# Performance work log

Hardware: AMD Instinct MI355X
Metric: run time of the kernel (lower is better)

The kernel has to match this reference:

```python
import jax, jax.numpy as jnp
from jax import lax

D_MODEL = 1024
BATCH = 8
SEQ = 2048
DEPTH = 2

MIX_WIDTH = D_MODEL // 2
N_BRANCH = 3
A_HEAD_DIM = 64
A_HEADS = MIX_WIDTH // A_HEAD_DIM
A_WIDTH = A_HEADS * A_HEAD_DIM
A_RANK_W = 64
A_RANK_A = 64
A_RANK_G = 128
A_GN_EPS = 64e-5
B_KEY_DIM = 128
B_VAL_DIM = 128
B_HEADS = MIX_WIDTH // B_VAL_DIM
B_WIDTH = B_HEADS * B_VAL_DIM
B_CHUNK = 64
C_HEAD_DIM = 64
C_HEADS = MIX_WIDTH // C_HEAD_DIM
C_KV_HEADS = 2
C_WIDTH = C_HEADS * C_HEAD_DIM
IDX_HEADS = 4
IDX_DIM = C_HEAD_DIM
TOPK_MAX = 256
Q_BLOCK = 128
ROPE_THETA = 10000.0
D_FF = 2816
CONV_WIDTH = 3
NORM_EPS = 1e-6

A_COLS = 3 * A_WIDTH + A_RANK_W + A_RANK_A + A_RANK_G
B_COLS = 4 * B_WIDTH
C_COLS = C_WIDTH + 2 * C_KV_HEADS * C_HEAD_DIM + IDX_HEADS * IDX_DIM + IDX_DIM + IDX_HEADS
GATE_COLS = N_BRANCH * D_MODEL
IN_COLS = A_COLS + B_COLS + C_COLS + GATE_COLS


F32 = jnp.float32


def _split(t, sizes):
    out, start = [], 0
    for s in sizes:
        out.append(t[..., start:start + s])
        start += s
    return out


def rms_norm(x, g):
    xf = x.astype(F32)
    y = xf * lax.rsqrt(jnp.mean(xf * xf, axis=-1, keepdims=True) + NORM_EPS)
    return (y * g.astype(F32)).astype(x.dtype)


def token_shift(p):
    return jnp.pad(p, ((0, 0), (1, 0), (0, 0)))[:, :-1]


def rope_tables(seq, dim):
    half = dim // 2
    inv_freq = ROPE_THETA ** (-jnp.arange(half, dtype=F32) * (2.0 / dim))
    ang = jnp.arange(seq, dtype=F32)[:, None] * inv_freq[None, :]
    return jnp.cos(ang), jnp.sin(ang)


def apply_rope(t, cos, sin):
    half = t.shape[-1] // 2
    tf = t.astype(F32)
    t1, t2 = tf[..., :half], tf[..., half:]
    c, s = cos[None, :, None, :], sin[None, :, None, :]
    return jnp.concatenate([t1 * c - t2 * s, t2 * c + t1 * s], axis=-1).astype(t.dtype)


def rwkv7_scan(r, w, k, v, a, b):
    bsz, _, heads, n = r.shape

    def step(state, inp):
        r_t, w_t, k_t, v_t, a_t, b_t = inp
        sa = jnp.einsum('bhij,bhj->bhi', state, a_t)
        state = (state * w_t[:, :, None, :] + sa[..., None] * b_t[:, :, None, :]
                 + v_t[..., None] * k_t[:, :, None, :])
        return state, jnp.einsum('bhij,bhj->bhi', state, r_t)

    xs = tuple(jnp.moveaxis(t, 1, 0) for t in (r, w, k, v, a, b))
    _, ys = lax.scan(step, jnp.zeros((bsz, heads, n, n), F32), xs)
    return jnp.moveaxis(ys, 0, 1)


def rwkv7_branch(p, mu, w0, w_up, a0, a_up, g_up, k_k, k_a, r_k, gn_g, gn_b):
    bsz, seq, _ = p.shape
    p = p + (token_shift(p) - p) * mu
    r, k, v, wd, ad, gd = _split(p, (A_WIDTH, A_WIDTH, A_WIDTH, A_RANK_W, A_RANK_A, A_RANK_G))
    w_log = -jax.nn.softplus(-(w0 + jnp.tanh(wd) @ w_up).astype(F32)) - 0.5
    decay = jnp.exp(-jnp.exp(w_log))
    a = jax.nn.sigmoid((a0 + ad @ a_up).astype(F32))
    g = jax.nn.sigmoid(gd) @ g_up

    def hd(t):
        return t.astype(F32).reshape(bsz, seq, A_HEADS, A_HEAD_DIM)

    kk = hd(k * k_k)
    kk = kk * lax.rsqrt(jnp.maximum(jnp.sum(kk * kk, axis=-1, keepdims=True), 1e-24))
    k_mod = hd(k.astype(F32) * (1.0 + (a - 1.0) * k_a.astype(F32)))
    r_h, v_h, a_h = hd(r), hd(v), hd(a)
    y = rwkv7_scan(r_h, hd(decay), k_mod, v_h, -kk, kk * a_h)
    mean = jnp.mean(y, axis=-1, keepdims=True)
    var = jnp.mean(jnp.square(y - mean), axis=-1, keepdims=True)
    y = ((y - mean) * lax.rsqrt(var + A_GN_EPS)).reshape(bsz, seq, A_WIDTH)
    y = y * gn_g.astype(F32) + gn_b.astype(F32)
    bonus = jnp.sum(r_h * k_mod * r_k.astype(F32), axis=-1, keepdims=True) * v_h
    y = y + bonus.reshape(bsz, seq, A_WIDTH)
    return (y * g.astype(F32)).astype(p.dtype)


def hgrn2_chunk_step(state, inp):
    q, k, g, v = inp
    b = jnp.cumsum(g, axis=2)
    causal = jnp.tril(jnp.ones((B_CHUNK, B_CHUNK), dtype=bool))
    diff = b[:, :, :, None, :] - b[:, :, None, :, :]
    decay = jnp.exp(jnp.where(causal[:, :, None], diff, -jnp.inf))
    scores = jnp.einsum('bhtd,bhsd,bhtsd->bhts', q, k, decay)
    o = (jnp.einsum('bhts,bhsv->bhtv', scores, v)
         + jnp.einsum('bhtd,bhdv->bhtv', q * jnp.exp(b), state))
    b_end = b[:, :, -1:, :]
    state = (state * jnp.exp(b_end)[:, :, 0, :, None]
             + jnp.einsum('bhsd,bhsv->bhdv', k * jnp.exp(b_end - b), v))
    return state, o


def hgrn2_branch(p, lb, gn_g):
    bsz, seq, _ = p.shape
    q, f, i, g = _split(p, (B_WIDTH, B_WIDTH, B_WIDTH, B_WIDTH))
    f = f.astype(F32)
    lb = lb.astype(F32)
    log_f = jnp.logaddexp(jnp.log(lb), jnp.log1p(-lb) + jax.nn.log_sigmoid(f))
    k_in = (1.0 - lb) * jax.nn.sigmoid(-f)
    n_chunk = seq // B_CHUNK

    def chunks(t, d):
        return t.astype(F32).reshape(bsz, n_chunk, B_CHUNK, B_HEADS, d).transpose(1, 0, 3, 2, 4)

    s0 = jnp.zeros((bsz, B_HEADS, B_KEY_DIM, B_VAL_DIM), F32)
    _, o = lax.scan(hgrn2_chunk_step, s0,
                    (chunks(q, B_KEY_DIM), chunks(k_in, B_KEY_DIM),
                     chunks(log_f, B_KEY_DIM), chunks(i, B_VAL_DIM)))
    o = o.transpose(1, 0, 3, 2, 4).reshape(bsz, seq, B_HEADS, B_VAL_DIM)
    o = o * lax.rsqrt(jnp.mean(o * o, axis=-1, keepdims=True) + NORM_EPS)
    o = o.reshape(bsz, seq, B_WIDTH) * gn_g.astype(F32) * jax.nn.silu(g.astype(F32))
    return o.astype(p.dtype)


def dsa_branch(p, cos, sin):
    bsz, seq, _ = p.shape
    kv_w = C_KV_HEADS * C_HEAD_DIM
    q, k, v, qi, ki, wi = _split(p, (C_WIDTH, kv_w, kv_w, IDX_HEADS * IDX_DIM, IDX_DIM, IDX_HEADS))
    q = apply_rope(q.reshape(bsz, seq, C_HEADS, C_HEAD_DIM), cos, sin)
    k = apply_rope(k.reshape(bsz, seq, C_KV_HEADS, C_HEAD_DIM), cos, sin)
    v = v.reshape(bsz, seq, C_KV_HEADS, C_HEAD_DIM)
    qi = apply_rope(qi.reshape(bsz, seq, IDX_HEADS, IDX_DIM), cos, sin)
    ki = apply_rope(ki[:, :, None, :], cos, sin)[:, :, 0, :].astype(F32)
    wi = wi.astype(F32) * (IDX_HEADS ** -0.5) * (IDX_DIM ** -0.5)
    n_blk = seq // Q_BLOCK
    k_sel = min(TOPK_MAX, seq // 4)
    group = C_HEADS // C_KV_HEADS
    s_pos = jnp.arange(seq)

    def blockify(t):
        return jnp.moveaxis(t.reshape(bsz, n_blk, Q_BLOCK, *t.shape[2:]), 1, 0)

    def attend(args):
        qb, qib, wib, t0 = args
        t_pos = t0 + jnp.arange(Q_BLOCK)
        causal = s_pos[None, :] <= t_pos[:, None]
        dots = jnp.einsum('bqhd,bsd->bqhs', qib.astype(F32), ki)
        score = jnp.einsum('bqhs,bqh->bqs', jax.nn.relu(dots), wib)
        score = jnp.where(causal[None], score, -jnp.inf)
        _, idx = lax.top_k(score, k_sel)
        kg = jax.vmap(lambda kb, ib: kb[ib])(k, idx)
        vg = jax.vmap(lambda vb, ib: vb[ib])(v, idx)
        valid = idx <= t_pos[None, :, None]
        qg = qb.reshape(bsz, Q_BLOCK, C_KV_HEADS, group, C_HEAD_DIM)
        logits = jnp.einsum('bqcgd,bqkcd->bqcgk', qg, kg).astype(F32) * (C_HEAD_DIM ** -0.5)
        logits = jnp.where(valid[:, :, None, None, :], logits, -jnp.inf)
        prob = jax.nn.softmax(logits, axis=-1).astype(vg.dtype)
        out = jnp.einsum('bqcgk,bqkcd->bqcgd', prob, vg)
        return out.reshape(bsz, Q_BLOCK, C_WIDTH)

    outs = lax.map(attend, (blockify(q), blockify(qi), blockify(wi),
                            jnp.arange(n_blk, dtype=jnp.int32) * Q_BLOCK))
    return jnp.moveaxis(outs, 0, 1).reshape(bsz, seq, C_WIDTH).astype(p.dtype)


def conv_glu(h, w_up, conv_w, conv_b, w_down):
    seq = h.shape[1]
    up = h @ w_up
    up_pad = jnp.pad(up, ((0, 0), (CONV_WIDTH - 1, 0), (0, 0)))
    c = conv_b
    for j in range(CONV_WIDTH):
        c = c + conv_w[j] * up_pad[:, j:j + seq]
    gate, val = _split(c, (D_FF, D_FF))
    return (jax.nn.silu(gate) * val) @ w_down


def setup_inputs(seed: int = 0) -> dict:
    key = jax.random.key(seed)
    ks = iter(jax.random.split(key, 32))

    def nrm(shape, scale):
        return jax.random.normal(next(ks), shape, F32) * scale

    def uni(shape, lo, hi):
        return jax.random.uniform(next(ks), shape, F32, lo, hi)

    f2 = 2 * D_FF
    return {
        'x': nrm((BATCH, SEQ, D_MODEL), 1.0),
        'norm_mix_g': 1.0 + nrm((DEPTH, D_MODEL), 0.02),
        'w_in': nrm((DEPTH, D_MODEL, IN_COLS), D_MODEL ** -0.5),
        'a_mu': uni((DEPTH, A_COLS), 0.0, 1.0),
        'a_w0': uni((DEPTH, A_WIDTH), -5.0, 0.0),
        'a_w_up': nrm((DEPTH, A_RANK_W, A_WIDTH), 0.5 * A_RANK_W ** -0.5),
        'a_a0': nrm((DEPTH, A_WIDTH), 0.5),
        'a_a_up': nrm((DEPTH, A_RANK_A, A_WIDTH), 0.5 * A_RANK_A ** -0.5),
        'a_g_up': nrm((DEPTH, A_RANK_G, A_WIDTH), A_RANK_G ** -0.5),
        'a_k_k': 0.85 + nrm((DEPTH, A_WIDTH), 0.05),
        'a_k_a': 1.0 + nrm((DEPTH, A_WIDTH), 0.05),
        'a_r_k': nrm((DEPTH, A_HEADS, A_HEAD_DIM), 0.1),
        'a_gn_g': 1.0 + nrm((DEPTH, A_WIDTH), 0.02),
        'a_gn_b': nrm((DEPTH, A_WIDTH), 0.02),
        'b_lb_logits': nrm((DEPTH, B_HEADS * B_KEY_DIM), 1.0),
        'b_gn_g': 1.0 + nrm((DEPTH, B_WIDTH), 0.02),
        'w_branch': nrm((DEPTH, N_BRANCH, MIX_WIDTH, D_MODEL), MIX_WIDTH ** -0.5),
        'w_o': nrm((DEPTH, D_MODEL, D_MODEL), D_MODEL ** -0.5),
        'norm_ffn_g': 1.0 + nrm((DEPTH, D_MODEL), 0.02),
        'w_up': nrm((DEPTH, D_MODEL, f2), D_MODEL ** -0.5),
        'conv_w': nrm((DEPTH, CONV_WIDTH, f2), CONV_WIDTH ** -0.5),
        'conv_b': nrm((DEPTH, f2), 0.02),
        'w_down': nrm((DEPTH, D_FF, D_MODEL), D_FF ** -0.5),
        'norm_final_g': 1.0 + nrm((D_MODEL,), 0.02),
    }


def reference(x, norm_mix_g, w_in, a_mu, a_w0, a_w_up, a_a0, a_a_up, a_g_up, a_k_k, a_k_a,
              a_r_k, a_gn_g, a_gn_b, b_lb_logits, b_gn_g, w_branch, w_o, norm_ffn_g,
              w_up, conv_w, conv_b, w_down, norm_final_g):
    bsz, seq, _ = x.shape
    cos, sin = rope_tables(seq, C_HEAD_DIM)
    lb_cum = jnp.cumsum(jax.nn.softmax(b_lb_logits.astype(F32), axis=0), axis=0)
    lower_bounds = lb_cum - lb_cum[0]
    h = x
    for layer in range(DEPTH):
        u = rms_norm(h, norm_mix_g[layer])
        p = u @ w_in[layer]
        p_a, p_b, p_c, p_gate = _split(p, (A_COLS, B_COLS, C_COLS, GATE_COLS))
        y_a = rwkv7_branch(p_a, a_mu[layer], a_w0[layer], a_w_up[layer], a_a0[layer],
                           a_a_up[layer], a_g_up[layer], a_k_k[layer], a_k_a[layer],
                           a_r_k[layer], a_gn_g[layer], a_gn_b[layer])
        y_b = hgrn2_branch(p_b, lower_bounds[layer], b_gn_g[layer])
        y_c = dsa_branch(p_c, cos, sin)
        ys = jnp.stack([y_a, y_b, y_c], axis=2)
        branch = jnp.einsum('bsnc,ncd->bsnd', ys, w_branch[layer])
# ... rest of the reference not shown
```

## Files before the change

### kernel.hip

```cpp
#include <hip/hip_runtime.h>
#include <hip/hip_cooperative_groups.h>
#include <cstdio>
#include <cstdint>
namespace cg = cooperative_groups;

#ifndef PHMASK
#define PHMASK 2047
#endif
#ifndef REPMASK
#define REPMASK 0
#endif
#ifndef PROBE_DOUBLE
#define PROBE_DOUBLE 0
#endif
#ifndef PROBE_SCAN2
#define PROBE_SCAN2 0
#endif
#ifndef TKMASK
#define TKMASK 7
#endif
#ifndef MK_SINGLE
#define MK_SINGLE 1
#endif

#define LAS __attribute__((address_space(3)))
typedef unsigned short bf16_t;
typedef short bf16x8 __attribute__((ext_vector_type(8)));
typedef float f32x4 __attribute__((ext_vector_type(4)));
typedef float f32x2 __attribute__((ext_vector_type(2)));
typedef unsigned u32x4 __attribute__((ext_vector_type(4)));
typedef unsigned u32x2 __attribute__((ext_vector_type(2)));

constexpr int T_TOK = 16384, SEQ = 2048, DM = 1024;
constexpr int LDP = 6208;
constexpr int COL_PA = 1024, COL_PB = 2816, COL_PC = 4864;
constexpr int COL_YA = 1024, COL_MRG = 1536, COL_G = 2816, COL_YB = 3840, COL_YC = 4864, COL_ACT = 1024;
constexpr int C_Q = 4864, C_K = 5376, C_QI = 5632, C_KI = 5888, C_WI = 5952;
constexpr int IN_COLS = 8004, DFF = 2816, F2 = 5632;
constexpr size_t WS_WIN = 0, WS_WG = 10485760, WS_WBR = 16777216, WS_WO = 19922944, WS_WUP = 22020096, WS_WDN = 33554432;
constexpr size_t WS_P = 39321600, WS_HALO = 242745344, WS_VT = WS_HALO, WS_ROPE = 265814016, WS_BAR = 266338304, WS_BND = WS_HALO + 4194304, WS_SCAL = WS_HALO + 8388608;
constexpr int LDS_BYTES = 153600;
constexpr int SCS = 2052;
constexpr int MASK_OFF = 16 * SCS * 4;

struct Args { const float* in[24]; float* out; unsigned char* ws; int ph_lo, ph_hi; };

__device__ __forceinline__ unsigned f2bf(float f) { unsigned u = __builtin_bit_cast(unsigned, f); return (u + 0x7fffu + ((u >> 16) & 1u)) >> 16; }
__device__ __forceinline__ unsigned pk2(float lo, float hi) { return f2bf(lo) | (f2bf(hi) << 16); }
__device__ __forceinline__ float bf2f(bf16_t b) { return __builtin_bit_cast(float, (unsigned)b << 16); }
__device__ __forceinline__ float bflo(unsigned w) { return __builtin_bit_cast(float, w << 16); }
__device__ __forceinline__ float bfhi(unsigned w) { return __builtin_bit_cast(float, w & 0xffff0000u); }
__device__ __forceinline__ float wave_sum(float v) {
#pragma unroll
    for (int o = 1; o < 64; o <<= 1) v += __shfl_xor(v, o);
    return v;
}
__device__ __forceinline__ int wave_sum_i(int v) {
#pragma unroll
    for (int o = 1; o < 64; o <<= 1) v += __shfl_xor(v, o);
    return v;
}
template <int CTRL> __device__ __forceinline__ float dpp_mov(float x) {
    return __builtin_bit_cast(float, __builtin_amdgcn_update_dpp(0, __builtin_bit_cast(int, x), CTRL, 0xF, 0xF, true));
}
__device__ __forceinline__ float red8(float x) { x += dpp_mov<0xB1>(x); x += dpp_mov<0x4E>(x); x += dpp_mov<0x141>(x); return x; }
__device__ __forceinline__ float red16(float x) { x = red8(x); x += dpp_mov<0x140>(x); return x; }
__device__ __forceinline__ float sigmoidf_(float x) { return 1.f / (1.f + __expf(-x)); }

namespace pg8 {
constexpr int BM = 256, BK = 64, HALF = 128, HTB = HALF * BK * 2, NXCD = 8, WGM = 8;
__device__ __forceinline__ int lds_byte(int r, int c) { const int st = (r >> 4) * 2 + (c >> 5), rr = r & 15, cc = c & 31, ob = rr * 64 + cc * 2; return st * 1024 + (ob ^ (((ob >> 9) & 1) << 5)); }
__device__ __forceinline__ void stage_rc(int b, int& R, int& C) { const int st = b / 1024, sb = b % 1024, swz = sb ^ (((sb >> 9) & 1) << 5); R = (st >> 1) * 16 + swz / 64; C = (st & 1) * 32 + (swz % 64) / 2; }
__device__ __forceinline__ int perm32(int rho) { const int n = rho >> 4, i = rho & 15; return 8 * (i >> 2) + 4 * n + (i & 3); }
// ... 42 lines not shown
#pragma unroll
    for (int a = 0; a < 2; ++a)
#pragma unroll
        for (int b = 0; b < 2; ++b)
#pragma unroll
            for (int m = 0; m < 4; ++m)
#pragma unroll
                for (int n = 0; n < 2; ++n) acc[a][b][m][n] = (f32x4){0.f, 0.f, 0.f, 0.f};
    bf16x8 At[4][2], B0[2][2], B1[2][2];
    const char* cA = (const char*)g.A + (size_t)cur.pm * tstepA; const char* cB = (const char*)g.Bt + (size_t)cur.pn * tstepB;
    PG8_STAGE(PG8_SB(0, 0), cB, voffB); PG8_STAGE(PG8_SB(0, 1), cB + hstepB, voffB); PG8_STAGE(PG8_SA(0, 0), cA, voffA); PG8_STAGE(PG8_SA(0, 1), cA + hstepA, voffA);
    if (wr == 1) PG8_BAR;
    PG8_WAIT_V(2); PG8_BAR;
    PG8_STAGE(PG8_SB(1, 0), cB + kstep, voffB); PG8_STAGE(PG8_SA(1, 0), cA + kstep, voffA); PG8_STAGE(PG8_SB(1, 1), cB + hstepB + kstep, voffB);
    PG8_WAIT_V(6); PG8_BAR;
    for (;;) {
        const bool has_next = S.next(ui + 1, nxt);
        const char* nA = has_next ? (const char*)g.A + (size_t)nxt.pm * tstepA : cA; const char* nB = has_next ? (const char*)g.Bt + (size_t)nxt.pn * tstepB : cB;
        for (int t = 0; t < nt; t += 2) {
            const bool last = (t == nt - 2);
            const char* a1 = cA + (size_t)(t + 1) * kstep;
            const char* a2 = last ? nA : cA + (size_t)(t + 2) * kstep; const char* b2 = last ? nB : cB + (size_t)(t + 2) * kstep;
            const char* a3 = a2 + kstep; const char* b3 = b2 + kstep;
            PG8_LDB(B0, 0, 0); PG8_LDB(B1, 0, 1); PG8_SCHED; PG8_LDA(At, 0, 0); PG8_STAGE(PG8_SA(1, 1), a1 + hstepA, voffA);
            PG8_WAIT_V(8); PG8_WAIT_L(0); PG8_BAR; PG8_MMA(0, 0, At, B0); PG8_MMA(0, 1, At, B1); PG8_BAR; PG8_SCHED;
            PG8_LDA(At, 0, 1); PG8_STAGE(PG8_SB(0, 0), b2, voffB); PG8_STAGE(PG8_SB(0, 1), b2 + hstepB, voffB); PG8_STAGE(PG8_SA(0, 0), a2, voffA);
            PG8_WAIT_V(8); PG8_WAIT_L(0); PG8_BAR; PG8_MMA(1, 0, At, B0); PG8_MMA(1, 1, At, B1); PG8_BAR; PG8_SCHED;
            PG8_LDB(B0, 1, 0); PG8_LDB(B1, 1, 1); PG8_SCHED; PG8_LDA(At, 1, 0); PG8_STAGE(PG8_SA(0, 1), a2 + hstepA, voffA);
            PG8_WAIT_V(8); PG8_WAIT_L(0); PG8_BAR; PG8_MMA(0, 0, At, B0); PG8_MMA(0, 1, At, B1); PG8_BAR; PG8_SCHED;
            PG8_LDA(At, 1, 1); PG8_STAGE(PG8_SB(1, 0), b3, voffB); PG8_STAGE(PG8_SB(1, 1), b3 + hstepB, voffB); PG8_STAGE(PG8_SA(1, 0), a3, voffA);
            PG8_WAIT_V(8); PG8_WAIT_L(0); PG8_BAR; PG8_MMA(1, 0, At, B0); PG8_MMA(1, 1, At, B1); PG8_BAR; PG8_SCHED;
        }
        if constexpr (ALIGN_EPI) { if (wr == 0) PG8_BAR; }
        E(acc, cur, wr, wc, fr, fq);
        if (!has_next) break;
#pragma unroll
        for (int a = 0; a < 2; ++a)
#pragma unroll
            for (int b = 0; b < 2; ++b)
#pragma unroll
                for (int m = 0; m < 4; ++m)
#pragma unroll
                    for (int n = 0; n < 2; ++n) acc[a][b][m][n] = (f32x4){0.f, 0.f, 0.f, 0.f};
        cur = nxt; cA = nA; cB = nB; ++ui;
        if constexpr (ALIGN_EPI) { if (wr == 1) PG8_BAR; }
    }
    PG8_WAIT_V(0);
    if constexpr (!ALIGN_EPI) { if (wr == 0) PG8_BAR; }
    PG8_BAR;
#undef PG8_SA
#undef PG8_SB
#undef PG8_STAGE
#undef PG8_LDA
#undef PG8_LDB
#undef PG8_MMA
#undef PG8_WAIT_V
#undef PG8_WAIT_L
#undef PG8_BAR
#undef PG8_SCHED
}

typedef f32x4 AccT[2][2][4][2];

struct EpiInProj {
    bf16_t* P; bf16_t* VT; const float* rope; bf16_t* BND;
    __device__ __forceinline__ void operator()(AccT& acc, const Unit& u, int wr, int wc, int fr, int fq) const {
        const int row0 = u.pm * BM + wr * 64 + fr, colb = u.pn * BM + wc * 32 + 8 * fq;
#pragma unroll
        for (int ai = 0; ai < 2; ++ai)
#pragma unroll
            for (int m = 0; m < 4; ++m) {
                const int row = row0 + ai * HALF + m * 16, t = row & (SEQ - 1);
                bf16_t* rowp = P + (size_t)row * LDP + COL_PA;
#pragma unroll
                for (int bj = 0; bj < 2; ++bj) {
                    const int c = colb + bj * HALF;
                    f32x4 v0 = acc[ai][bj][m][0], v1 = acc[ai][bj][m][1];
                    if (u.pn >= 15) {
                        const int cl = c - 3840;
                        if (cl < 640 || (cl >= 768 && cl < 1088)) {
                            const float* cs = rope + ((size_t)t * 32 + ((cl & 63) >> 1)) * 2;
                            const f32x4 r0 = *(const f32x4*)cs, r1 = *(const f32x4*)(cs + 4);
                            f32x4 o0, o1;
                            o0[0] = v0[0] * r0[0] - v0[1] * r0[1]; o0[1] = v0[1] * r0[0] + v0[0] * r0[1];
                            o0[2] = v0[2] * r0[2] - v0[3] * r0[3]; o0[3] = v0[3] * r0[2] + v0[2] * r0[3];
                            o1[0] = v1[0] * r1[0] - v1[1] * r1[1]; o1[1] = v1[1] * r1[0] + v1[0] * r1[1];
                            o1[2] = v1[2] * r1[2] - v1[3] * r1[3]; o1[3] = v1[3] * r1[2] + v1[2] * r1[3];
                            v0 = o0; v1 = o1;
                        }
                    }
                    u32x4 w; w.x = cvt_pk_bf16(v0[0], v0[1]); w.y = cvt_pk_bf16(v0[2], v0[3]); w.z = cvt_pk_bf16(v1[0], v1[1]); w.w = cvt_pk_bf16(v1[2], v1[3]);
                    *(u32x4*)(rowp + c) = w;
                    if (u.pn < 7 && fr == 15) *(u32x4*)(BND + (size_t)(row >> 4) * 1792 + c) = w;
                    if (u.pn == 17 && bj == 1) {
                        const int cv = c - 3840 - 640, b = row >> 11;
                        bf16_t* vt = VT + ((size_t)(b * 2 + (cv >> 6)) * 64 + (cv & 63)) * SEQ + t;
                        vt[0 * SEQ] = (bf16_t)(w.x & 0xffffu); vt[1 * SEQ] = (bf16_t)(w.x >> 16);
                        vt[2 * SEQ] = (bf16_t)(w.y & 0xffffu); vt[3 * SEQ] = (bf16_t)(w.y >> 16);
                        vt[4 * SEQ] = (bf16_t)(w.z & 0xffffu); vt[5 * SEQ] = (bf16_t)(w.z >> 16);
                        vt[6 * SEQ] = (bf16_t)(w.w & 0xffffu); vt[7 * SEQ] = (bf16_t)(w.w >> 16);
                    }
                }
            }
    }
};
struct EpiGate {
    bf16_t* P;
    __device__ __forceinline__ void operator()(AccT& acc, const Unit& u, int wr, int wc, int fr, int fq) const {
        const int row0 = u.pm * BM + wr * 64 + fr, colb = u.pn * BM + wc * 32 + 8 * fq;
#pragma unroll
        for (int ai = 0; ai < 2; ++ai)
#pragma unroll
            for (int m = 0; m < 4; ++m) {
                bf16_t* rowp = P + (size_t)(row0 + ai * HALF + m * 16) * LDP + COL_G + colb;
#pragma unroll
                for (int bj = 0; bj < 2; ++bj) {
                    const f32x4 v0 = acc[ai][bj][m][0], v1 = acc[ai][bj][m][1];
                    u32x4 w; w.x = cvt_pk_bf16(sigmoidf_(v0[0]), sigmoidf_(v0[1])); w.y = cvt_pk_bf16(sigmoidf_(v0[2]), sigmoidf_(v0[3]));
                    w.z = cvt_pk_bf16(sigmoidf_(v1[0]), sigmoidf_(v1[1])); w.w = cvt_pk_bf16(sigmoidf_(v1[2]), sigmoidf_(v1[3]));
                    *(u32x4*)(rowp + bj * HALF) = w;
                }
            }
    }
};
struct EpiMergeAcc {
    bf16_t* P; int first;
    __device__ __forceinline__ void operator()(AccT& acc, const Unit& u, int wr, int wc, int fr, int fq) const {
        const int row0 = u.pm * BM + wr * 64 + fr, colb = u.pn * BM + wc * 32 + 8 * fq;
#pragma unroll
        for (int ai = 0; ai < 2; ++ai)
#pragma unroll
            for (int m = 0; m < 4; ++m) {
                bf16_t* rowb = P + (size_t)(row0 + ai * HALF + m * 16) * LDP + colb;
#pragma unroll
                for (int bj = 0; bj < 2; ++bj) {
                    const f32x4 v0 = acc[ai][bj][m][0], v1 = acc[ai][bj][m][1];
                    const u32x4 gq = *(const u32x4*)(rowb + COL_G + bj * HALF);
                    u32x4 mq = (u32x4){0u, 0u, 0u, 0u};
                    if (!first) mq = *(const u32x4*)(rowb + COL_MRG + bj * HALF);
                    const unsigned ga = gq.x, gb = gq.y, gc = gq.z, gd = gq.w;
                    const unsigned ma = mq.x, mb = mq.y, mc = mq.z, md = mq.w;
                    u32x4 w;
                    w.x = cvt_pk_bf16(bflo(ma) + bflo(ga) * v0[0], bfhi(ma) + bfhi(ga) * v0[1]);
                    w.y = cvt_pk_bf16(bflo(mb) + bflo(gb) * v0[2], bfhi(mb) + bfhi(gb) * v0[3]);
                    w.z = cvt_pk_bf16(bflo(mc) + bflo(gc) * v1[0], bfhi(mc) + bfhi(gc) * v1[1]);
                    w.w = cvt_pk_bf16(bflo(md) + bflo(gd) * v1[2], bfhi(md) + bfhi(gd) * v1[3]);
                    *(u32x4*)(rowb + COL_MRG + bj * HALF) = w;
                }
            }
    }
};
struct EpiResid {
    const float* base; float* out;
    __device__ __forceinline__ void operator()(AccT& acc, const Unit& u, int wr, int wc, int fr, int fq) const {
        const int row0 = u.pm * BM + wr * 64 + fr, colb = u.pn * BM + wc * 32 + 8 * fq;
#pragma unroll
        for (int ai = 0; ai < 2; ++ai)
#pragma unroll
            for (int m = 0; m < 4; ++m) {
                const size_t off = (size_t)(row0 + ai * HALF + m * 16) * DM + colb;
#pragma unroll
                for (int bj = 0; bj < 2; ++bj) {
                    const f32x4 b0 = *(const f32x4*)(base + off + bj * HALF), b1 = *(const f32x4*)(base + off + bj * HALF + 4);
                    *(f32x4*)(out + off + bj * HALF) = b0 + acc[ai][bj][m][0];
                    *(f32x4*)(out + off + bj * HALF + 4) = b1 + acc[ai][bj][m][1];
                }
            }
    }
};
struct EpiUp {
    bf16_t* P; float* HALO; const float* cw; const float* cb; LAS float* CW;
    __device__ __forceinline__ void operator()(AccT& acc, const Unit& u, int wr, int wc, int fr_in, int fq_in) const {
        int fr = fr_in, fq = fq_in;
        asm volatile("" : "+v"(fr), "+v"(fq));
        const int row0 = u.pm * BM + wr * 64 + fr;
        const int jb = u.pn * 128 + wc * 32 + 8 * fq;
        {
            const int tl = (wr * 4 + wc) * 64 + fq * 16 + fr;
#pragma unroll
            for (int it = 0; it < 2; ++it) { const int k = tl + 512 * it, p = k >> 8, col = k & 255, co = (col >> 7) * DFF + u.pn * 128 + (col & 127);
                CW[k] = (p < 3) ? cw[p * F2 + co] : cb[co]; }
            asm volatile("s_waitcnt lgkmcnt(0)" ::: "memory"); __builtin_amdgcn_s_barrier(); asm volatile("" ::: "memory");
        }
#pragma unroll
        for (int ai = 0; ai < 2; ++ai) {
            const int s = u.pm * 4 + ai * 2 + wr;
#pragma unroll
            for (int bj = 0; bj < 2; ++bj)
#pragma unroll
                for (int n = 0; n < 2; ++n) {
                    const int colp = u.pn * BM + bj * HALF + wc * 32 + 8 * fq + 4 * n;
                    if (fr < 2) *(f32x4*)(HALO + (size_t)(s * 4 + fr) * F2 + colp) = acc[ai][bj][0][n];
                    if (fr >= 14) *(f32x4*)(HALO + (size_t)(s * 4 + fr - 12) * F2 + colp) = acc[ai][bj][3][n];
                }
        }
#pragma unroll
        for (int ai = 0; ai < 2; ++ai)
#pragma unroll
            for (int m = 0; m < 4; ++m) {
                const int row = row0 + ai * HALF + m * 16;
#pragma unroll
                for (int n = 0; n < 2; ++n) {
                    f32x4 cv[2];
// ... 70 lines not shown
    }
}
__device__ __forceinline__ void rms_pass(const Ctx& X, const float* src, const float* g, bf16_t* obf, float* of32) {
    const int gw = X.bid * 8 + X.wave, NGW = X.G * 8, lane = X.lane;
    const f32x4* gr = (const f32x4*)g + lane;
    f32x4 gg[4];
#pragma unroll
    for (int j = 0; j < 4; ++j) gg[j] = gr[64 * j];
#pragma unroll 1
    for (int m = gw; m < T_TOK; m += 4 * NGW) {
        f32x4 v[4][4]; float ss[4]; int mr[4];
#pragma unroll
        for (int r = 0; r < 4; ++r) { mr[r] = m + r * NGW; const int ml = mr[r] < T_TOK ? mr[r] : m; const f32x4* x = (const f32x4*)(src + (size_t)ml * DM) + lane;
#pragma unroll
            for (int j = 0; j < 4; ++j) v[r][j] = x[64 * j]; }
#pragma unroll
        for (int r = 0; r < 4; ++r) { float a = 0.f;
#pragma unroll
            for (int j = 0; j < 4; ++j) a += (v[r][j].x * v[r][j].x + v[r][j].y * v[r][j].y) + (v[r][j].z * v[r][j].z + v[r][j].w * v[r][j].w);
            ss[r] = 1.f / sqrtf(wave_sum(a) * (1.f / DM) + 1e-6f); }
#pragma unroll
        for (int r = 0; r < 4; ++r) {
            if (mr[r] < T_TOK) {
#pragma unroll
                for (int j = 0; j < 4; ++j) {
                    const f32x4 o = v[r][j] * ss[r] * gg[j];
                    if (obf) { u32x2 w; w.x = pk2(o.x, o.y); w.y = pk2(o.z, o.w); *((u32x2*)(obf + (size_t)mr[r] * LDP) + lane + 64 * j) = w; }
                    else *((f32x4*)(of32 + (size_t)mr[r] * DM) + lane + 64 * j) = o;
                }
            }
        }
    }
}
__device__ __forceinline__ void phase_prep(const Ctx& X, LAS unsigned char* lds, int layer) {
    LAS float* scr = (LAS float*)(lds + X.wave * 8448);
    const int gw = X.bid * 8 + X.wave, NGW = X.G * 8;
    constexpr int I_IN = 16 * 160, I_G = 16 * 96, I_BR = 8 * 32, I_O = 16 * 32, I_UP = 16 * 176, I_DN = 44 * 32;
    constexpr int NITEMS = I_IN + I_G + 3 * I_BR + I_O + I_UP + I_DN;
    const float* w_in = X.in[2] + (size_t)layer * DM * IN_COLS;
    const float* w_br = X.in[16] + (size_t)layer * 3 * 512 * DM;
    const float* w_o = X.in[17] + (size_t)layer * DM * DM;
    const float* w_up = X.in[19] + (size_t)layer * DM * F2;
    const float* w_dn = X.in[22] + (size_t)layer * DFF * DM;
    for (int it = gw; it < NITEMS; it += NGW) {
        int r = it;
        if (r < I_IN) { tr_item(w_in, IN_COLS, DM, 5120, X.Win, 1, r, scr, X.lane); continue; } r -= I_IN;
        if (r < I_G) { tr_item(w_in, IN_COLS, DM, 3072, X.Wg, 2, r, scr, X.lane); continue; } r -= I_G;
        if (r < 3 * I_BR) { const int b = r / I_BR; tr_item(w_br + (size_t)b * 512 * DM, DM, 512, DM, X.Wbr + (size_t)b * DM * 512, 0, r % I_BR, scr, X.lane); continue; } r -= 3 * I_BR;
        if (r < I_O) { tr_item(w_o, DM, DM, DM, X.Wo, 0, r, scr, X.lane); continue; } r -= I_O;
        if (r < I_UP) { tr_item(w_up, F2, DM, F2, X.Wup, 3, r, scr, X.lane); continue; } r -= I_UP;
        tr_item(w_dn, DM, DFF, DM, X.Wdn, 0, r, scr, X.lane);
    }
    const float* h = (layer == 0) ? X.in[0] : X.out;
    const float* g = X.in[1] + (size_t)layer * DM;
    rms_pass(X, h, g, X.P, nullptr);
    if (layer == 0) {
        for (int idx = X.bid * 512 + X.tid; idx < SEQ * 32; idx += X.G * 512) {
            const int t = idx >> 5, p = idx & 31;
            const float inv = exp2f(-(float)p * 0.03125f * 13.287712379549449f);
            const float ang = (float)t * inv;
            const double rev = (double)ang * 0.15915494309189535;
            const float fr = (float)(rev - floor(rev));
            X.ROPE[2 * idx] = __builtin_amdgcn_cosf(fr); X.ROPE[2 * idx + 1] = __builtin_amdgcn_sinf(fr);
        }
    }
}

__device__ __forceinline__ float wave_sum_fast(float x) {
    x = red16(x);
    const float r0 = __builtin_bit_cast(float, __builtin_amdgcn_readlane(__builtin_bit_cast(int, x), 0)), r1 = __builtin_bit_cast(float, __builtin_amdgcn_readlane(__builtin_bit_cast(int, x), 16));
    const float r2 = __builtin_bit_cast(float, __builtin_amdgcn_readlane(__builtin_bit_cast(int, x), 32)), r3 = __builtin_bit_cast(float, __builtin_amdgcn_readlane(__builtin_bit_cast(int, x), 48));
    return (r0 + r1) + (r2 + r3);
}
#define LDS_BAR() do { asm volatile("s_waitcnt lgkmcnt(0)" ::: "memory"); __builtin_amdgcn_s_barrier(); asm volatile("" ::: "memory"); } while (0)
constexpr int RW_TS = 16, RW_NCH = SEQ / RW_TS, RW_BUF = 33280;
__device__ __forceinline__ void phase_rwkv_pre(const Ctx& X, LAS unsigned char* lds, int layer) {
    LAS float* Rr = (LAS float*)(lds);           LAS float* Kk = (LAS float*)(lds + 8192);   LAS float* Vv = (LAS float*)(lds + 16384);
    LAS float* W1 = (LAS float*)(lds + 24576);   LAS float* AS = (LAS float*)(lds + 32768);
    LAS bf16_t* WDb = (LAS bf16_t*)(lds + 40960);
    LAS bf16_t* ADb = (LAS bf16_t*)(lds + 45568);
    LAS bf16_t* WTu = (LAS bf16_t*)(lds + 50176);
    LAS bf16_t* WTa = (LAS bf16_t*)(lds + 59392);
    LAS float* MU = (LAS float*)(lds + 68608);
    const int tid = X.tid, lane = tid & 63, wv = X.wave;
    const float* mu = X.in[3] + layer * 1792;
    const float* w0 = X.in[4] + layer * 512;   const float* w_up = X.in[5] + (size_t)layer * 64 * 512;
    const float* a0 = X.in[6] + layer * 512;   const float* a_up = X.in[7] + (size_t)layer * 64 * 512;
    const float* k_k = X.in[9] + layer * 512;  const float* k_a = X.in[10] + layer * 512;  const float* r_k = X.in[11] + layer * 512;
// ... 808 lines not shown
            __builtin_amdgcn_fence(__ATOMIC_ACQUIRE, "agent");
            asm volatile("s_waitcnt vmcnt(0)" ::: "memory");
        }
    }
    __syncthreads();
}

__global__ void __launch_bounds__(512, 2) mk_fwd(Args args) {
    extern __shared__ __attribute__((aligned(16))) unsigned char lds_raw[];
    LAS unsigned char* lds = (LAS unsigned char*)lds_raw;
    Ctx X;
#pragma unroll
    for (int i = 0; i < 24; ++i) X.in[i] = args.in[i];
    X.out = args.out; X.ws = args.ws;
    X.P = (bf16_t*)(args.ws + WS_P); X.VT = (bf16_t*)(args.ws + WS_VT); X.HALO = (float*)(args.ws + WS_HALO); X.ROPE = (float*)(args.ws + WS_ROPE);
    X.Win = (bf16_t*)(args.ws + WS_WIN); X.Wg = (bf16_t*)(args.ws + WS_WG); X.Wbr = (bf16_t*)(args.ws + WS_WBR);
    X.Wo = (bf16_t*)(args.ws + WS_WO); X.Wup = (bf16_t*)(args.ws + WS_WUP); X.Wdn = (bf16_t*)(args.ws + WS_WDN);
    X.tid = threadIdx.x; X.lane = X.tid & 63; X.wave = __builtin_amdgcn_readfirstlane(X.tid >> 6); X.G = gridDim.x; X.bid = blockIdx.x;

#if PROBE_DOUBLE
    for (int ph2 = args.ph_lo * 2; ph2 < args.ph_hi * 2; ++ph2) {
        const int ph = ph2 >> 1;
        const int layer = ph / 11, sub = ph % 11;
        const bool skip_ = (ph2 & 1) && !(ph < 22 && ((REPMASK >> sub) & 1));
#else
    volatile LAS unsigned* bst = (volatile LAS unsigned*)(lds + LDS_BYTES - 64);
    if (threadIdx.x < 2) bst[threadIdx.x] = 0u;
    __syncthreads();
    XcdBarrier gbar = xcd_barrier_post((unsigned*)(args.ws + WS_BAR), bst);
    for (int ph = args.ph_lo; ph < args.ph_hi; ++ph) {
        const int layer = ph / 11, sub = ph % 11;
        const bool skip_ = false;
#endif
        { int t_ = threadIdx.x; asm volatile("" : "+v"(t_)); X.tid = t_; X.lane = t_ & 63; }

        if (skip_) {
        } else if (ph == 22 && (PHMASK & 1024)) {
            const int gw = X.bid * 8 + X.wave, NGW = X.G * 8;
            (void)gw; (void)NGW; rms_pass(X, X.out, X.in[23], nullptr, X.out);
        } else if (sub == 0 && (PHMASK & 1)) {
            phase_prep(X, lds, layer);
        } else if (sub == 1 && (PHMASK & 2)) {
            pg8::Gemm g{X.P, X.Win, LDP, DM, DM}; pg8::StaticOrder S; S.init(T_TOK, 5120, X.G, X.bid);
            pg8::EpiInProj E{X.P, X.VT, X.ROPE, (bf16_t*)(X.ws + WS_BND)};
            pg8::gemm_phase<pg8::EpiInProj, true>(lds, g, S, E, X.tid);
        } else if (sub == 2 && (PHMASK & 4)) {
            phase_rwkv_pre(X, lds, layer);
        } else if (sub == 3 && (PHMASK & 4)) {
            phase_mixers(X, lds, layer);
        } else if (sub == 4 && (PHMASK & 8)) {
            phase_hgrn_post(X, layer);
            { const int gw = X.bid * 8 + X.wave, NGW = X.G * 8; const float* hh = (layer == 0) ? X.in[0] : X.out; const float* g = X.in[1] + (size_t)layer * DM;
              (void)gw; (void)NGW; rms_pass(X, hh, g, X.P, nullptr); }
        } else if (sub == 5 && (PHMASK & 16)) {
#pragma unroll 1
            for (int br = 0; br < 3; ++br) {
                { pg8::Gemm g{X.P, X.Wg + (size_t)br * DM * DM, LDP, DM, DM}; pg8::StaticOrder S; S.init(T_TOK, DM, X.G, X.bid);
                  int t_ = X.tid; asm volatile("" : "+v"(t_));
                  pg8::EpiGate E{X.P}; pg8::gemm_phase<pg8::EpiGate, true>(lds, g, S, E, t_); }
                { const int ycol = br == 0 ? COL_YA : (br == 1 ? COL_YB : COL_YC);
                  pg8::Gemm g{X.P + ycol, X.Wbr + (size_t)br * DM * 512, LDP, 512, 512}; pg8::StaticOrder S; S.init(T_TOK, DM, X.G, X.bid);
                  int t_ = X.tid; asm volatile("" : "+v"(t_));
                  pg8::EpiMergeAcc E{X.P, br == 0 ? 1 : 0}; pg8::gemm_phase<pg8::EpiMergeAcc, true>(lds, g, S, E, t_); }
            }
        } else if (sub == 6 && (PHMASK & 32)) {
            pg8::Gemm g{X.P + COL_MRG, X.Wo, LDP, DM, DM}; pg8::StaticOrder S; S.init(T_TOK, DM, X.G, X.bid);
            pg8::EpiResid E{layer == 0 ? X.in[0] : X.out, X.out};
            pg8::gemm_phase<pg8::EpiResid, true>(lds, g, S, E, X.tid);
        } else if (sub == 7 && (PHMASK & 64)) {
            const int gw = X.bid * 8 + X.wave, NGW = X.G * 8;
            const float* g = X.in[18] + (size_t)layer * DM;
            (void)gw; (void)NGW; rms_pass(X, X.out, g, X.P, nullptr);
        } else if (sub == 8 && (PHMASK & 128)) {
            pg8::Gemm g{X.P, X.Wup, LDP, DM, DM}; pg8::StaticOrder S; S.init(T_TOK, F2, X.G, X.bid);
            pg8::EpiUp E{X.P, X.HALO, X.in[20] + (size_t)layer * 3 * F2, X.in[21] + (size_t)layer * F2, (LAS float*)(lds + 131072)};
            pg8::gemm_phase<pg8::EpiUp, true>(lds, g, S, E, X.tid);
        } else if (sub == 9 && (PHMASK & 256)) {
            phase_fixup(X, layer);
        } else if (sub == 10 && (PHMASK & 512)) {
            pg8::Gemm g{X.P + COL_ACT, X.Wdn, LDP, DFF, DFF}; pg8::StaticOrder S; S.init(T_TOK, DM, X.G, X.bid);
            pg8::EpiResid E{X.out, X.out};
            pg8::gemm_phase<pg8::EpiResid, true>(lds, g, S, E, X.tid);
        }
#if PROBE_DOUBLE
        if (ph2 + 1 < args.ph_hi * 2) cg::this_grid().sync();
#else
        if (ph + 1 < args.ph_hi) { if (args.ph_hi > 1000) cg::this_grid().sync(); else xcd_barrier(gbar); }
#endif
    }
}

extern "C" void kernel_launch(void* const* d_in, const int* in_sizes, int n_in, void* d_out, int out_size, void* d_ws, size_t ws_size, hipStream_t stream) {
    static int grid = 0;
    if (grid == 0) {
        int dev = 0, cus = 0, per_cu = 0;
        (void)hipGetDevice(&dev);
        (void)hipDeviceGetAttribute(&cus, hipDeviceAttributeMultiprocessorCount, dev);
        if (hipFuncSetAttribute((const void*)mk_fwd, hipFuncAttributeMaxDynamicSharedMemorySize, LDS_BYTES) != hipSuccess) fprintf(stderr, "kernel_launch: hipFuncSetAttribute failed\n");
        if (hipOccupancyMaxActiveBlocksPerMultiprocessor(&per_cu, (const void*)mk_fwd, 512, LDS_BYTES) != hipSuccess || per_cu < 1) { fprintf(stderr, "kernel_launch: occupancy query gave %d\n", per_cu); per_cu = 1; }
        (void)hipGetLastError();
        grid = cus * 1;
        if (grid <= 0) grid = 256;
        if (ws_size < (size_t)268435456) fprintf(stderr, "kernel_launch: workspace too small (%zu)\n", ws_size);
    }
    Args a{};
    for (int i = 0; i < 24; ++i) a.in[i] = (const float*)d_in[i];
    a.out = (float*)d_out; a.ws = (unsigned char*)d_ws;
#if MK_SINGLE
    (void)hipMemsetAsync((char*)d_ws + WS_BAR, 0, 16384, stream);
    a.ph_lo = 0; a.ph_hi = 23;
    void* kargs[] = {&a};
    hipError_t e = hipLaunchCooperativeKernel((const void*)mk_fwd, dim3(grid), dim3(512), kargs, LDS_BYTES, stream);
    if (e != hipSuccess) fprintf(stderr, "cooperative launch failed: %s (grid %d)\n", hipGetErrorString(e), grid);
#else
    for (int ph = 0; ph < 23; ++ph) {
        a.ph_lo = ph; a.ph_hi = ph + 1;
        hipLaunchKernelGGL(mk_fwd, dim3(grid), dim3(512), LDS_BYTES, stream, a);
    }
#endif
}
```

Baseline: 2.968 ms.

## Fuse RMSNorm into residual GEMM epilogues via cross-block row-sum exchange

The W_o and down-projection GEMM epilogues now add the residual, compute per-row partial sums of squares, and exchange them across the column tiles of each row block through global atomics and a spin-wait counter. Each tile then applies the following RMSNorm (the FFN norm, the next layer's mix norm, or the final norm) directly. This drops the separate normalization phases and their grid barriers, plus one re-read of the hidden state. In exchange it adds an inter-block spin wait that assumes all 256 blocks are co-resident (grid==256), and a bounded spin that could silently proceed on timeout.

```diff
diff --git a/kernel.hip b/kernel.hip
--- a/kernel.hip
+++ b/kernel.hip
@@ -38,7 +38,7 @@
 constexpr int C_Q = 4864, C_K = 5376, C_QI = 5632, C_KI = 5888, C_WI = 5952;
 constexpr int IN_COLS = 8004, DFF = 2816, F2 = 5632;
 constexpr size_t WS_WIN = 0, WS_WG = 10485760, WS_WBR = 16777216, WS_WO = 19922944, WS_WUP = 22020096, WS_WDN = 33554432;
-constexpr size_t WS_P = 39321600, WS_HALO = 242745344, WS_VT = WS_HALO, WS_ROPE = 265814016, WS_BAR = 266338304, WS_BND = WS_HALO + 4194304, WS_SCAL = WS_HALO + 8388608;
+constexpr size_t WS_P = 39321600, WS_HALO = 242745344, WS_VT = WS_HALO, WS_ROPE = 265814016, WS_BAR = 266338304, WS_BND = WS_HALO + 4194304, WS_SCAL = WS_HALO + 8388608, WS_XC = WS_BAR + 16384, WS_XB = WS_XC + 65536;
 constexpr int LDS_BYTES = 153600;
 constexpr int SCS = 2052;
 constexpr int MASK_OFF = 16 * SCS * 4;
@@ -147,7 +147,7 @@
             PG8_WAIT_V(8); PG8_WAIT_L(0); PG8_BAR; PG8_MMA(1, 0, At, B0); PG8_MMA(1, 1, At, B1); PG8_BAR; PG8_SCHED;
         }
         if constexpr (ALIGN_EPI) { if (wr == 0) PG8_BAR; }
-        E(acc, cur, wr, wc, fr, fq);
+        if constexpr (!Epi::AFTER_DRAIN) E(acc, cur, wr, wc, fr, fq);
         if (!has_next) break;
 #pragma unroll
         for (int a = 0; a < 2; ++a)
@@ -163,6 +163,7 @@
     PG8_WAIT_V(0);
     if constexpr (!ALIGN_EPI) { if (wr == 0) PG8_BAR; }
     PG8_BAR;
+    if constexpr (Epi::AFTER_DRAIN) E.fused(acc, cur, wr, wc, fr, fq, lds, wid, lane);
 #undef PG8_SA
 #undef PG8_SB
 #undef PG8_STAGE
@@ -178,6 +179,7 @@
 typedef f32x4 AccT[2][2][4][2];
 
 struct EpiInProj {
+    static constexpr bool AFTER_DRAIN = false;
     bf16_t* P; bf16_t* VT; const float* rope; bf16_t* BND;
     __device__ __forceinline__ void operator()(AccT& acc, const Unit& u, int wr, int wc, int fr, int fq) const {
         const int row0 = u.pm * BM + wr * 64 + fr, colb = u.pn * BM + wc * 32 + 8 * fq;
@@ -220,6 +222,7 @@
     }
 };
 struct EpiGate {
+    static constexpr bool AFTER_DRAIN = false;
     bf16_t* P;
     __device__ __forceinline__ void operator()(AccT& acc, const Unit& u, int wr, int wc, int fr, int fq) const {
         const int row0 = u.pm * BM + wr * 64 + fr, colb = u.pn * BM + wc * 32 + 8 * fq;
@@ -239,6 +242,7 @@
     }
 };
 struct EpiMergeAcc {
+    static constexpr bool AFTER_DRAIN = false;
     bf16_t* P; int first;
     __device__ __forceinline__ void operator()(AccT& acc, const Unit& u, int wr, int wc, int fr, int fq) const {
         const int row0 = u.pm * BM + wr * 64 + fr, colb = u.pn * BM + wc * 32 + 8 * fq;
@@ -266,6 +270,7 @@
     }
 };
 struct EpiResid {
+    static constexpr bool AFTER_DRAIN = false;
     const float* base; float* out;
     __device__ __forceinline__ void operator()(AccT& acc, const Unit& u, int wr, int wc, int fr, int fq) const {
         const int row0 = u.pm * BM + wr * 64 + fr, colb = u.pn * BM + wc * 32 + 8 * fq;
@@ -283,7 +288,78 @@
             }
     }
 };
+struct EpiResidNorm {
+    static constexpr bool AFTER_DRAIN = true;
+    const float* base; float* out; const float* g; bf16_t* obf; float* of32; unsigned* xbuf; unsigned* cnt;
+    __device__ __forceinline__ void fused(AccT& acc, const Unit& u, int wr, int wc, int fr, int fq, LAS unsigned char* lds, int wid, int lane) const {
+        LAS float* Pl = (LAS float*)lds;
+        LAS float* S = (LAS float*)(lds + 8192);
+        const int row0 = u.pm * BM + wr * 64 + fr, colb = u.pn * BM + wc * 32 + 8 * fq;
+#pragma unroll
+        for (int ai = 0; ai < 2; ++ai)
+#pragma unroll
+            for (int m = 0; m < 4; ++m) {
+                const size_t off = (size_t)(row0 + ai * HALF + m * 16) * DM + colb;
+                float sq = 0.f;
+#pragma unroll
+                for (int bj = 0; bj < 2; ++bj) {
+                    const f32x4 b0 = *(const f32x4*)(base + off + bj * HALF), b1 = *(const f32x4*)(base + off + bj * HALF + 4);
+                    const f32x4 h0 = acc[ai][bj][m][0] + b0, h1 = acc[ai][bj][m][1] + b1;
+                    acc[ai][bj][m][0] = h0; acc[ai][bj][m][1] = h1;
+                    sq += (h0.x * h0.x + h0.y * h0.y) + (h0.z * h0.z + h0.w * h0.w) + (h1.x * h1.x + h1.y * h1.y) + (h1.z * h1.z + h1.w * h1.w);
+                }
+                sq += __shfl_xor(sq, 16); sq += __shfl_xor(sq, 32);
+                if (fq == 0) Pl[(ai * HALF + wr * 64 + m * 16 + fr) * 4 + wc] = sq;
+                if (m & 1) asm volatile("" ::: "memory");
+            }
+        asm volatile("s_waitcnt lgkmcnt(0)" ::: "memory"); __builtin_amdgcn_s_barrier(); asm volatile("" ::: "memory");
+        const int row = wid * 32 + (lane & 31);
+        if (lane < 32) {
+            const f32x4 p = *(const LAS f32x4*)&Pl[row * 4];
+            __hip_atomic_store(xbuf + ((size_t)(u.pm * BM + row) * 4 + u.pn), __builtin_bit_cast(unsigned, (p.x + p.y) + (p.z + p.w)), __ATOMIC_RELAXED, __HIP_MEMORY_SCOPE_AGENT);
+        }
+        asm volatile("s_waitcnt vmcnt(0)" ::: "memory");
+        if (lane == 0) __hip_atomic_fetch_add(cnt + 64 * u.pm, 1u, __ATOMIC_RELAXED, __HIP_MEMORY_SCOPE_AGENT);
+        if (wid == 0) {
+            unsigned sp = 0u;
+            while ((unsigned)__builtin_amdgcn_readfirstlane(__hip_atomic_load(cnt + 64 * u.pm, __ATOMIC_RELAXED, __HIP_MEMORY_SCOPE_AGENT)) < 32u) { __builtin_amdgcn_s_sleep(2); if (++sp > (1u << 22)) break; }
+            __builtin_amdgcn_fence(__ATOMIC_ACQUIRE, "agent");
+        }
+        asm volatile("s_waitcnt vmcnt(0) lgkmcnt(0)" ::: "memory"); __builtin_amdgcn_s_barrier(); asm volatile("" ::: "memory");
+        if (lane < 32) {
+            const unsigned* slot = xbuf + (size_t)(u.pm * BM + row) * 4; float tot = 0.f;
+#pragma unroll
+            for (int t = 0; t < 4; ++t) tot += __builtin_bit_cast(float, __hip_atomic_load(slot + t, __ATOMIC_RELAXED, __HIP_MEMORY_SCOPE_AGENT));
+            S[row] = 1.0f / sqrtf(tot * (1.f / DM) + 1e-6f);
+        }
+        asm volatile("s_waitcnt lgkmcnt(0)" ::: "memory"); __builtin_amdgcn_s_barrier(); asm volatile("" ::: "memory");
+        f32x4 gv[2][2];
+#pragma unroll
+        for (int bj = 0; bj < 2; ++bj)
+#pragma unroll
+            for (int n = 0; n < 2; ++n) gv[bj][n] = *(const f32x4*)(g + colb + bj * HALF + 4 * n);
+#pragma unroll
+        for (int ai = 0; ai < 2; ++ai)
+#pragma unroll
+            for (int m = 0; m < 4; ++m) {
+                const int rl = ai * HALF + wr * 64 + m * 16 + fr, rowg = u.pm * BM + rl;
+                const float rs = S[rl];
+#pragma unroll
+                for (int bj = 0; bj < 2; ++bj) {
+                    const f32x4 h0 = acc[ai][bj][m][0], h1 = acc[ai][bj][m][1];
+                    const size_t off = (size_t)rowg * DM + colb + bj * HALF;
+                    if (out) { *(f32x4*)(out + off) = h0; *(f32x4*)(out + off + 4) = h1; }
+                    const f32x4 o0 = h0 * rs * gv[bj][0], o1 = h1 * rs * gv[bj][1];
+                    if (obf) { u32x4 w; w.x = cvt_pk_bf16(o0[0], o0[1]); w.y = cvt_pk_bf16(o0[2], o0[3]); w.z = cvt_pk_bf16(o1[0], o1[1]); w.w = cvt_pk_bf16(o1[2], o1[3]);
+                        *(u32x4*)(obf + (size_t)rowg * LDP + colb + bj * HALF) = w; }
+                    else { *(f32x4*)(of32 + off) = o0; *(f32x4*)(of32 + off + 4) = o1; }
+                }
+                asm volatile("" ::: "memory");
+            }
+    }
+};
 struct EpiUp {
+    static constexpr bool AFTER_DRAIN = false;
     bf16_t* P; float* HALO; const float* cw; const float* cb; LAS float* CW;
     __device__ __forceinline__ void operator()(AccT& acc, const Unit& u, int wr, int wc, int fr_in, int fq_in) const {
         int fr = fr_in, fq = fq_in;
@@ -420,7 +496,7 @@
         }
     }
 }
-__device__ __forceinline__ void phase_prep(const Ctx& X, LAS unsigned char* lds, int layer) {
+__device__ __forceinline__ void phase_prep(const Ctx& X, LAS unsigned char* lds, int layer, bool do_u) {
     LAS float* scr = (LAS float*)(lds + X.wave * 8448);
     const int gw = X.bid * 8 + X.wave, NGW = X.G * 8;
     constexpr int I_IN = 16 * 160, I_G = 16 * 96, I_BR = 8 * 32, I_O = 16 * 32, I_UP = 16 * 176, I_DN = 44 * 32;
@@ -441,7 +517,7 @@
     }
     const float* h = (layer == 0) ? X.in[0] : X.out;
     const float* g = X.in[1] + (size_t)layer * DM;
-    rms_pass(X, h, g, X.P, nullptr);
+    if (do_u) rms_pass(X, h, g, X.P, nullptr);
     if (layer == 0) {
         for (int idx = X.bid * 512 + X.tid; idx < SEQ * 32; idx += X.G * 512) {
             const int t = idx >> 5, p = idx & 31;
@@ -1316,6 +1392,8 @@
         const int layer = ph / 11, sub = ph % 11;
         const bool skip_ = false;
 #endif
+        const bool fusedn = (X.G == 256) && (args.ph_hi - args.ph_lo > 1);
+        if (fusedn && (ph == 22 || sub == 7)) continue;
         { int t_ = threadIdx.x; asm volatile("" : "+v"(t_)); X.tid = t_; X.lane = t_ & 63; }
 
         if (skip_) {
@@ -1323,7 +1401,7 @@
             const int gw = X.bid * 8 + X.wave, NGW = X.G * 8;
             (void)gw; (void)NGW; rms_pass(X, X.out, X.in[23], nullptr, X.out);
         } else if (sub == 0 && (PHMASK & 1)) {
-            phase_prep(X, lds, layer);
+            phase_prep(X, lds, layer, !(fusedn && layer > 0));
         } else if (sub == 1 && (PHMASK & 2)) {
             pg8::Gemm g{X.P, X.Win, LDP, DM, DM}; pg8::StaticOrder S; S.init(T_TOK, 5120, X.G, X.bid);
             pg8::EpiInProj E{X.P, X.VT, X.ROPE, (bf16_t*)(X.ws + WS_BND)};
@@ -1349,8 +1427,14 @@
             }
         } else if (sub == 6 && (PHMASK & 32)) {
             pg8::Gemm g{X.P + COL_MRG, X.Wo, LDP, DM, DM}; pg8::StaticOrder S; S.init(T_TOK, DM, X.G, X.bid);
+            if (fusedn) {
+                pg8::EpiResidNorm E{layer == 0 ? X.in[0] : X.out, X.out, X.in[18] + (size_t)layer * DM, X.P, nullptr,
+                                    (unsigned*)(X.ws + WS_XB) + (size_t)(layer * 2) * 65536, (unsigned*)(X.ws + WS_XC) + (layer * 2) * 4096};
+                pg8::gemm_phase<pg8::EpiResidNorm, false>(lds, g, S, E, X.tid);
+            } else {
             pg8::EpiResid E{layer == 0 ? X.in[0] : X.out, X.out};
             pg8::gemm_phase<pg8::EpiResid, true>(lds, g, S, E, X.tid);
+            }
         } else if (sub == 7 && (PHMASK & 64)) {
             const int gw = X.bid * 8 + X.wave, NGW = X.G * 8;
             const float* g = X.in[18] + (size_t)layer * DM;
@@ -1363,13 +1447,20 @@
             phase_fixup(X, layer);
         } else if (sub == 10 && (PHMASK & 512)) {
             pg8::Gemm g{X.P + COL_ACT, X.Wdn, LDP, DFF, DFF}; pg8::StaticOrder S; S.init(T_TOK, DM, X.G, X.bid);
+            if (fusedn) {
+                const bool last = (layer == 1);
+                pg8::EpiResidNorm E{X.out, last ? nullptr : X.out, last ? X.in[23] : X.in[1] + (size_t)DM, last ? nullptr : X.P, last ? X.out : nullptr,
+                                    (unsigned*)(X.ws + WS_XB) + (size_t)(layer * 2 + 1) * 65536, (unsigned*)(X.ws + WS_XC) + (layer * 2 + 1) * 4096};
+                pg8::gemm_phase<pg8::EpiResidNorm, false>(lds, g, S, E, X.tid);
+            } else {
             pg8::EpiResid E{X.out, X.out};
             pg8::gemm_phase<pg8::EpiResid, true>(lds, g, S, E, X.tid);
+            }
         }
 #if PROBE_DOUBLE
         if (ph2 + 1 < args.ph_hi * 2) cg::this_grid().sync();
 #else
-        if (ph + 1 < args.ph_hi) { if (args.ph_hi > 1000) cg::this_grid().sync(); else xcd_barrier(gbar); }
+        if (ph + 1 < args.ph_hi && !(fusedn && ph == 21)) { if (args.ph_hi > 1000) cg::this_grid().sync(); else xcd_barrier(gbar); }
 #endif
     }
 }
@@ -1391,7 +1482,7 @@
     for (int i = 0; i < 24; ++i) a.in[i] = (const float*)d_in[i];
     a.out = (float*)d_out; a.ws = (unsigned char*)d_ws;
 #if MK_SINGLE
-    (void)hipMemsetAsync((char*)d_ws + WS_BAR, 0, 16384, stream);
+    (void)hipMemsetAsync((char*)d_ws + WS_BAR, 0, 16384 + 65536, stream);
     a.ph_lo = 0; a.ph_hi = 23;
     void* kargs[] = {&a};
     hipError_t e = hipLaunchCooperativeKernel((const void*)mk_fwd, dim3(grid), dim3(512), kargs, LDS_BYTES, stream);
```

Result: no change. 2.922 ms (-1.6%).
